# Optimization experiments

Hardware: AMD Instinct MI355X
Metric: run time of the kernel (lower is better)

Reference implementation:

```python
"""Hybrid decoder layer: sandwich-normalised parallel token mixers (Griffin RG-LRU branch + sliding-window GQA with attention sinks) merged by per-channel sigmoid gates, followed by a sandwich-normalised squared-ReLU MLP.

Inputs:  x (BATCH, SEQ, D_MODEL) float32, positions (BATCH, SEQ) int32, per-layer weights stacked on a leading DEPTH axis.
Output:  (BATCH, SEQ, D_MODEL).
"""
import jax, jax.numpy as jnp
from jax import lax
import numpy as np

D_MODEL = 2048
BATCH = 4
SEQ = 8192
DEPTH = 1

D_RNN = 2048
N_RNN_BLOCKS = 8
RNN_BLOCK = D_RNN // N_RNN_BLOCKS
CONV_WIDTH = 4
LRU_C = 8.0
N_Q_HEADS = 32
N_KV_HEADS = 4
HEAD_DIM = 64
Q_GROUP = N_Q_HEADS // N_KV_HEADS
WINDOW = 128
ATTN_BLOCK = 128
ROPE_THETA = 10000.0
D_FF = 4 * D_MODEL
RMS_EPS = 1e-6
NEG_INF = -1e30

IN_SPLITS = (D_RNN, D_RNN, N_Q_HEADS * HEAD_DIM, N_KV_HEADS * HEAD_DIM, N_KV_HEADS * HEAD_DIM, D_MODEL, D_MODEL)
IN_OFFSETS = tuple(int(o) for o in np.cumsum(IN_SPLITS)[:-1])
D_IN = int(sum(IN_SPLITS))


def rmsnorm(x, g):
    xf = x.astype(jnp.float32)
    y = xf * lax.rsqrt(jnp.mean(xf * xf, axis=-1, keepdims=True) + RMS_EPS)
    return (y * g.astype(jnp.float32)).astype(x.dtype)


def rope(x, positions):
    half = HEAD_DIM // 2
    inv_freq = ROPE_THETA ** (-jnp.arange(0, HEAD_DIM, 2, dtype=jnp.float32) / HEAD_DIM)
    ang = positions.astype(jnp.float32)[..., None] * inv_freq
    cos = jnp.cos(ang)[:, :, None, :]
    sin = jnp.sin(ang)[:, :, None, :]
    xf = x.astype(jnp.float32)
    x1, x2 = xf[..., :half], xf[..., half:]
    out = jnp.concatenate([x1 * cos - x2 * sin, x2 * cos + x1 * sin], axis=-1)
    return out.astype(x.dtype)


def causal_depthwise_conv(x, w, b):
    S = x.shape[1]
    xp = jnp.pad(x, ((0, 0), (CONV_WIDTH - 1, 0), (0, 0)))
    y = b
    for k in range(CONV_WIDTH):
        y = y + xp[:, k:k + S] * w[k]
    return y


def rg_lru(x, positions, w_a, b_a, w_x, b_x, lam):
    B, S, _ = x.shape
    xf = x.astype(jnp.float32)
    xb = xf.reshape(B, S, N_RNN_BLOCKS, RNN_BLOCK)
    r = jax.nn.sigmoid(jnp.einsum('bsni,nij->bsnj', xb, w_a.astype(jnp.float32)).reshape(B, S, D_RNN) + b_a)
    i = jax.nn.sigmoid(jnp.einsum('bsni,nij->bsnj', xb, w_x.astype(jnp.float32)).reshape(B, S, D_RNN) + b_x)
    log_a = -LRU_C * r * jax.nn.softplus(-lam.astype(jnp.float32))
    a = jnp.exp(log_a)
    mult = jnp.sqrt(-jnp.expm1(2.0 * log_a))
    reset = (positions == 0)[..., None]
    a = jnp.where(reset, 0.0, a)
    mult = jnp.where(reset, 1.0, mult)
    b = mult * (i * xf)

    def combine(left, right):
        a_l, b_l = left
        a_r, b_r = right
        return a_l * a_r, a_r * b_l + b_r

    _, h = lax.associative_scan(combine, (a, b), axis=1)
    return h.astype(x.dtype)


def sliding_window_sink_attention(q, k, v, sinks):
    B, S = q.shape[0], q.shape[1]
    T = ATTN_BLOCK
    NB = S // T
    scale = HEAD_DIM ** -0.5
    qb = q.reshape(B, NB, T, N_KV_HEADS, Q_GROUP, HEAD_DIM) * scale
    kb = k.reshape(B, NB, T, N_KV_HEADS, HEAD_DIM)
    vb = v.reshape(B, NB, T, N_KV_HEADS, HEAD_DIM)
    pad = ((0, 0), (1, 0), (0, 0), (0, 0), (0, 0))
    kk = jnp.concatenate([jnp.pad(kb, pad)[:, :-1], kb], axis=2)
    vv = jnp.concatenate([jnp.pad(vb, pad)[:, :-1], vb], axis=2)
    scores = jnp.einsum('bnqhgd,bnkhd->bnhgqk', qb, kk).astype(jnp.float32)
    qi = jnp.arange(T)[:, None]
    ki = jnp.arange(2 * T)[None, :]
    dist = qi + T - ki
    band = (dist >= 0) & (dist < WINDOW)
    not_pad = (jnp.arange(NB)[:, None, None] > 0) | (ki >= T)[None]
    valid = (band[None] & not_pad)[None, :, None, None]
    scores = jnp.where(valid, scores, NEG_INF)
    sink = sinks.astype(jnp.float32).reshape(N_KV_HEADS, Q_GROUP)[None, None, :, :, None, None]
    m = jnp.maximum(jnp.max(scores, axis=-1, keepdims=True), sink)
    p = jnp.exp(scores - m)
    denom = jnp.sum(p, axis=-1, keepdims=True) + jnp.exp(sink - m)
    probs = (p / denom).astype(v.dtype)
    out = jnp.einsum('bnhgqk,bnkhd->bnqhgd', probs, vv)
    return out.reshape(B, S, N_Q_HEADS * HEAD_DIM)


def setup_inputs(seed: int = 0) -> dict:
    key = jax.random.key(seed)
    ks = jax.random.split(key, 20)
    f32 = jnp.float32
    L = DEPTH

    def nrm(k, shape, scale):
        return jax.random.normal(k, shape, f32) * scale

    def gain(k):
        return 1.0 + 0.05 * jax.random.normal(k, (L, D_MODEL), f32)

    x = jax.random.normal(ks[0], (BATCH, SEQ, D_MODEL), f32)
    positions = jnp.broadcast_to(jnp.arange(SEQ, dtype=jnp.int32)[None, :], (BATCH, SEQ))
    u = jax.random.uniform(ks[9], (L, D_RNN), f32, 0.9, 0.999)
    a0 = u ** (1.0 / LRU_C)
    lru_lambda = jnp.log(a0) - jnp.log1p(-a0)
    return {
        "x": x,
        "positions": positions,
        "norm_mix_pre": gain(ks[1]),
        "w_in": nrm(ks[2], (L, D_MODEL, D_IN), D_MODEL ** -0.5),
        "conv_w": nrm(ks[3], (L, CONV_WIDTH, D_RNN), CONV_WIDTH ** -0.5),
        "conv_b": nrm(ks[4], (L, D_RNN), 0.01),
        "w_rg_a": nrm(ks[5], (L, N_RNN_BLOCKS, RNN_BLOCK, RNN_BLOCK), RNN_BLOCK ** -0.5),
        "b_rg_a": nrm(ks[6], (L, D_RNN), 0.01),
        "w_rg_x": nrm(ks[7], (L, N_RNN_BLOCKS, RNN_BLOCK, RNN_BLOCK), RNN_BLOCK ** -0.5),
        "b_rg_x": nrm(ks[8], (L, D_RNN), 0.01),
        "lru_lambda": lru_lambda,
        "attn_sinks": nrm(ks[10], (L, N_Q_HEADS), 0.5),
        "w_rnn_proj": nrm(ks[11], (L, D_RNN, D_MODEL), D_RNN ** -0.5),
        "w_attn_proj": nrm(ks[12], (L, N_Q_HEADS * HEAD_DIM, D_MODEL), (N_Q_HEADS * HEAD_DIM) ** -0.5),
        "w_out": nrm(ks[13], (L, D_MODEL, D_MODEL), D_MODEL ** -0.5),
        "norm_mix_post": gain(ks[14]),
        "norm_mlp_pre": gain(ks[15]),
        "w_mlp_up": nrm(ks[16], (L, D_MODEL, D_FF), D_MODEL ** -0.5),
        "w_mlp_down": nrm(ks[17], (L, D_FF, D_MODEL), D_FF ** -0.5),
        "norm_mlp_post": gain(ks[18]),
    }


def reference(x, positions, norm_mix_pre, w_in, conv_w, conv_b, w_rg_a, b_rg_a, w_rg_x, b_rg_x, lru_lambda, attn_sinks, w_rnn_proj, w_attn_proj, w_out, norm_mix_post, norm_mlp_pre, w_mlp_up, w_mlp_down, norm_mlp_post):
    B, S, _ = x.shape
    for l in range(DEPTH):
        h = rmsnorm(x, norm_mix_pre[l])
        proj = h @ w_in[l]
        xr, yr, q, k, v, g_rnn, g_attn = jnp.split(proj, IN_OFFSETS, axis=-1)
        xr = causal_depthwise_conv(xr, conv_w[l], conv_b[l])
        xr = rg_lru(xr, positions, w_rg_a[l], b_rg_a[l], w_rg_x[l], b_rg_x[l], lru_lambda[l])
        y_rnn = xr * jax.nn.gelu(yr)
        q = rope(q.reshape(B, S, N_Q_HEADS, HEAD_DIM), positions)
        k = rope(k.reshape(B, S, N_KV_HEADS, HEAD_DIM), positions)
        v = v.reshape(B, S, N_KV_HEADS, HEAD_DIM)
        y_att = sliding_window_sink_attention(q, k, v, attn_sinks[l])
        mix = jax.nn.sigmoid(g_rnn) * (y_rnn @ w_rnn_proj[l]) + jax.nn.sigmoid(g_attn) * (y_att @ w_attn_proj[l])
        x = x + rmsnorm(mix @ w_out[l], norm_mix_post[l])
        h = rmsnorm(x, norm_mlp_pre[l])
        u = jnp.square(jax.nn.relu(h @ w_mlp_up[l]))
        x = x + rmsnorm(u @ w_mlp_down[l], norm_mlp_post[l])
    return x
```

## Files before the change

kernel.hip:

```cpp
#include <hip/hip_runtime.h>
#include <hip/hip_cooperative_groups.h>
#include <cstdio>
#include <cstdint>
namespace cg = cooperative_groups;

#define LAS __attribute__((address_space(3)))
typedef unsigned short bf16_t;
typedef short bf16x8 __attribute__((ext_vector_type(8)));
typedef short s16x4 __attribute__((ext_vector_type(4)));
typedef float f32x4 __attribute__((ext_vector_type(4)));
typedef float f32x2 __attribute__((ext_vector_type(2)));
typedef float f32x16 __attribute__((ext_vector_type(16)));
typedef unsigned u32x4 __attribute__((ext_vector_type(4)));
typedef unsigned u32x2 __attribute__((ext_vector_type(2)));

constexpr int D_MODEL = 2048, BATCH = 4, SEQ = 8192, M_TOK = BATCH * SEQ;
constexpr int D_RNN = 2048, D_FF = 8192, D_IN = 10752;
constexpr int OFF_XR = 0, OFF_YR = 2048, OFF_Q = 4096, OFF_K = 6144, OFF_V = 6400, OFF_GR = 6656, OFF_GA = 8704;
constexpr float RMS_EPS = 1e-6f;
constexpr float LOG2E = 1.4426950408889634f;

constexpr size_t MiB = 1u << 20;
constexpr size_t WS_COS = 0, WS_SIN = 4 * MiB, WS_SUMA = 8 * MiB, WS_SUMB = 10 * MiB, WS_HIN = 12 * MiB;
constexpr size_t WS_WRGA = 14 * MiB, WS_WRGX = 15 * MiB, WS_WIN = 16 * MiB, WS_WRNN = 58 * MiB, WS_WATT = 66 * MiB, WS_WOUT = 74 * MiB;
constexpr size_t WS_WUP = 82 * MiB, WS_WDN = 114 * MiB, WS_P = 146 * MiB, WS_H = 818 * MiB, WS_U = 146 * MiB, WS_D = 658 * MiB, WS_CTL = 946 * MiB, WS_END = 947 * MiB;

constexpr int LDS_BYTES = 147456;

typedef __bf16 bf16x2_t __attribute__((ext_vector_type(2)));
__device__ __forceinline__ unsigned cvt_pk_bf16(float lo, float hi) { const f32x2 v = {lo, hi}; const bf16x2_t b = __builtin_convertvector(v, bf16x2_t); return __builtin_bit_cast(unsigned, b); }
__device__ __forceinline__ float bf2f(unsigned short b) { return __uint_as_float(((unsigned)b) << 16); }
__device__ __forceinline__ float bflo(unsigned w) { return __uint_as_float(w << 16); }
__device__ __forceinline__ float bfhi(unsigned w) { return __uint_as_float(w & 0xffff0000u); }
__device__ __forceinline__ float sigmoidf_(float v) { return __builtin_amdgcn_rcpf(1.0f + __builtin_amdgcn_exp2f(-v * LOG2E)); }
__device__ __forceinline__ float gelu_tanh(float v) { const float u = 1.5957691216057308f * (v + 0.044715f * v * v * v); return v * sigmoidf_(u); }
__device__ __forceinline__ float wave_sum(float v) {
#pragma unroll
    for (int o = 1; o < 64; o <<= 1) v += __shfl_xor(v, o);
    return v;
}

namespace pg8 {
// ... 26 lines not shown
#pragma unroll
            for (int m = 0; m < 4; ++m) { bf16_t* rowp = O + (size_t)(row0 + ai * HALF + m * 16) * ldc + col0;
#pragma unroll
                for (int bj = 0; bj < 2; ++bj) { f32x4 v0 = acc[ai][bj][m][0], v1 = acc[ai][bj][m][1];
#pragma unroll
                    for (int e = 0; e < 4; ++e) {
                        if (ACT == 1) { v0[e] = gelu_tanh(v0[e]); v1[e] = gelu_tanh(v1[e]); }
                        if (ACT == 2) { v0[e] = sigmoidf_(v0[e]); v1[e] = sigmoidf_(v1[e]); }
                        if (ACT == 3) { const float a0 = fmaxf(v0[e], 0.f), a1 = fmaxf(v1[e], 0.f); v0[e] = a0 * a0; v1[e] = a1 * a1; }
                    }
                    u32x4 w; w.x = cvt_pk_bf16(v0[0], v0[1]); w.y = cvt_pk_bf16(v0[2], v0[3]); w.z = cvt_pk_bf16(v1[0], v1[1]); w.w = cvt_pk_bf16(v1[2], v1[3]);
                    *(u32x4*)(rowp + bj * HALF) = w; } }
    }
    __device__ __forceinline__ void operator()(const f32x4 (&acc)[2][2][4][2], const Unit& u, int wr, int wc, int fr, int fq) const {
        if (mode == 3) { run<3>(acc, u, wr, wc, fr, fq); return; }
        const int seg = u.pn;
        if (seg >= 8 && seg < 16) run<1>(acc, u, wr, wc, fr, fq);
        else if (seg >= 26) run<2>(acc, u, wr, wc, fr, fq);
        else run<0>(acc, u, wr, wc, fr, fq);
    }
};
struct EpiGate {
    static constexpr bool PERM = true;
    bf16_t* G; const bf16_t* P; int ld;
    __device__ __forceinline__ void operator()(const f32x4 (&acc)[2][2][4][2], const Unit& u, int wr, int wc, int fr, int fq) const {
        const int row0 = u.pm * BM + wr * 64 + fr, col0 = u.pn * BM + wc * 32 + 8 * fq;
#pragma unroll
        for (int ai = 0; ai < 2; ++ai)
#pragma unroll
            for (int m = 0; m < 4; ++m) { const size_t ro = (size_t)(row0 + ai * HALF + m * 16) * ld + col0;
// ... 15 lines not shown
    __device__ __forceinline__ void operator()(const f32x4 (&acc)[2][2][4][2], const Unit& u, int wr, int wc, int fr, int fq) const {
        const int row0 = u.pm * BM + wr * 64 + fr, col0 = u.pn * BM + wc * 32 + 4 * fq;
#pragma unroll
        for (int ai = 0; ai < 2; ++ai)
#pragma unroll
            for (int m = 0; m < 4; ++m) { float* rowp = O + (size_t)(row0 + ai * HALF + m * 16) * ldc + col0;
#pragma unroll
                for (int bj = 0; bj < 2; ++bj)
#pragma unroll
                    for (int n = 0; n < 2; ++n) *(f32x4*)(rowp + bj * HALF + n * 16) = acc[ai][bj][m][n]; }
    }
};

template <class Epi>
__device__ __forceinline__ void gemm_phase(LAS unsigned char* lds, const Gemm g, const StaticOrder& S, const Epi& E) {
    const int tid = threadIdx.x, wid = __builtin_amdgcn_readfirstlane(tid >> 6), lane = tid & 63, wr = wid >> 2, wc = wid & 3, fr = lane & 15, fq = lane >> 4;
    const int K = g.K, nt = K / BK, lda = g.lda;
    unsigned voffA[2], voffB[2];
#pragma unroll
    for (int i = 0; i < 2; ++i) { int R, C; stage_rc(tid * 16 + i * 8192, R, C); const int Rb = Epi::PERM ? ((R & ~31) + perm32(R & 31)) : R;
        voffA[i] = (unsigned)(R * lda + C) * 2u; voffB[i] = (unsigned)(Rb * K + C) * 2u; }
    const size_t kstep = (size_t)(BK * 2);
    const size_t hstepA = (size_t)HALF * lda * 2, hstepB = (size_t)HALF * K * 2;
    const size_t tstepA = 2 * hstepA, tstepB = 2 * hstepB;
    const unsigned ldsw = (unsigned)wid * 1024u;
    const int aoff = lds_byte(wr * 64 + fr, fq * 8), boff = lds_byte(wc * 32 + fr, fq * 8);
#define PG8_SA(b, h) (((b) * 2 + (h)) * HTB)
#define PG8_SB(b, h) ((4 + (b) * 2 + (h)) * HTB)
#define PG8_STAGE(bufoff, gbase, voff) do { _Pragma("unroll") for (int _i = 0; _i < 2; ++_i) \
        __builtin_amdgcn_global_load_lds((const unsigned*)((const char*)(gbase) + (voff)[_i]), (LAS unsigned*)(lds + (bufoff) + ldsw + _i * 8192), 16, 0, 0); } while (0)
#define PG8_LDA(dst, b, h) do { _Pragma("unroll") for (int m = 0; m < 4; ++m) _Pragma("unroll") for (int k = 0; k < 2; ++k) dst[m][k] = *(const LAS bf16x8*)(lds + PG8_SA(b, h) + aoff + m * 2048 + k * 1024); } while (0)
// ... 89 lines not shown
    asm volatile("s_waitcnt lgkmcnt(0)" ::: "memory");
}

__device__ __forceinline__ void rms_row_to_bf16(const float* xrow, const float* g, bf16_t* orow, int lane) {
    const f32x4* xr = (const f32x4*)xrow + lane; const f32x4* gr = (const f32x4*)g + lane;
    f32x4 v[8]; float s = 0.f;
#pragma unroll
    for (int j = 0; j < 8; ++j) { v[j] = xr[64 * j]; s += (v[j].x * v[j].x + v[j].y * v[j].y) + (v[j].z * v[j].z + v[j].w * v[j].w); }
    const float rstd = 1.0f / sqrtf(wave_sum(s) * (1.f / D_MODEL) + RMS_EPS);
    u32x2* o8 = (u32x2*)orow + lane;
#pragma unroll
    for (int j = 0; j < 8; ++j) { const f32x4 gg = gr[64 * j]; u32x2 w; w.x = cvt_pk_bf16(v[j].x * rstd * gg.x, v[j].y * rstd * gg.y); w.y = cvt_pk_bf16(v[j].z * rstd * gg.z, v[j].w * rstd * gg.w); o8[64 * j] = w; }
}

constexpr int XC_LD = 264;
template <bool FINAL>
__device__ __forceinline__ void rnn_tile(const Args& a, LAS unsigned char* lds, int tile, int nblk) {
    const int tid = threadIdx.x, lane = tid & 63, w = __builtin_amdgcn_readfirstlane(tid >> 6), hi = lane >> 5, l32 = lane & 31;
    bf16_t* proj = (bf16_t*)(a.ws + WS_P);
    LAS bf16_t* xc = (LAS bf16_t*)lds;
    LAS unsigned* rmask = (LAS unsigned*)(lds + 128 * XC_LD * 2);
    const int tok0 = tile * 128, sidx0 = (tile & 63) * 128;
    {
        const int cgp = tid & 31, ts = tid >> 5, ch = nblk * 256 + cgp * 8;
        float wk[4][8], bb[8];
#pragma unroll
        for (int k = 0; k < 4; ++k) { const f32x4 w0 = *(const f32x4*)(a.conv_w + k * D_RNN + ch), w1 = *(const f32x4*)(a.conv_w + k * D_RNN + ch + 4);
            wk[k][0] = w0.x; wk[k][1] = w0.y; wk[k][2] = w0.z; wk[k][3] = w0.w; wk[k][4] = w1.x; wk[k][5] = w1.y; wk[k][6] = w1.z; wk[k][7] = w1.w; }
        { const f32x4 b0 = *(const f32x4*)(a.conv_b + ch), b1 = *(const f32x4*)(a.conv_b + ch + 4); bb[0] = b0.x; bb[1] = b0.y; bb[2] = b0.z; bb[3] = b0.w; bb[4] = b1.x; bb[5] = b1.y; bb[6] = b1.z; bb[7] = b1.w; }
        u32x4 raw[11];
#pragma unroll
        for (int j = 0; j < 11; ++j) { const int tl = ts * 8 + j - 3;
            if (sidx0 + tl >= 0) raw[j] = *(const u32x4*)(proj + (size_t)(tok0 + tl) * D_IN + OFF_XR + ch); else raw[j] = (u32x4){0u, 0u, 0u, 0u}; }
#pragma unroll
        for (int j = 0; j < 8; ++j) { float y[8];
#pragma unroll
            for (int e = 0; e < 8; ++e) y[e] = bb[e];
// ... 17 lines not shown
    bf16x8 fa[4], fx[4];
#pragma unroll
    for (int p = 0; p < 3; ++p) { fa[p] = *(const bf16x8*)(wa + 16 * p); fx[p] = *(const bf16x8*)(wx + 16 * p); }
#pragma unroll
    for (int kk = 0; kk < 16; ++kk) {
        if (kk + 3 < 16) { fa[(kk + 3) & 3] = *(const bf16x8*)(wa + 16 * (kk + 3)); fx[(kk + 3) & 3] = *(const bf16x8*)(wx + 16 * (kk + 3)); }
#pragma unroll
        for (int mb = 0; mb < 4; ++mb) {
            const bf16x8 af = *(const LAS bf16x8*)(xc + (32 * mb + l32) * XC_LD + 16 * kk + 8 * hi);
            ga[mb] = __builtin_amdgcn_mfma_f32_32x32x16_bf16(af, fa[kk & 3], ga[mb], 0, 0, 0);
            gx[mb] = __builtin_amdgcn_mfma_f32_32x32x16_bf16(af, fx[kk & 3], gx[mb], 0, 0, 0);
        }
    }
    const float bav = a.b_rg_a[c], bxv = a.b_rg_x[c];
    const float nsp = -8.0f * LOG2E * log1pf(expf(-a.lam[c]));
    float H = 0.f, Atot = 1.f;
    if (FINAL) H = ((const float*)(a.ws + WS_HIN))[(size_t)tile * D_RNN + c];
    bf16_t* yrp = proj + (size_t)tok0 * D_IN + OFF_YR + c;
#pragma unroll
    for (int mb = 0; mb < 4; ++mb) {
        const unsigned mw = rmask[mb];
        float av[16], bv[16];
#pragma unroll
        for (int i = 0; i < 16; ++i) {
            const int row = 8 * (i >> 2) + 4 * hi + (i & 3);
            const float r = sigmoidf_(ga[mb][i] + bav), ig = sigmoidf_(gx[mb][i] + bxv);
            float aa = __builtin_amdgcn_exp2f(nsp * r);
            float mult = sqrtf(fmaxf(fmaf(-aa, aa, 1.0f), 0.f));
            if ((mw >> row) & 1u) { aa = 0.f; mult = 1.f; }
            const float xv = bf2f(xc[(32 * mb + row) * XC_LD + cl]);
            av[i] = aa; bv[i] = mult * ig * xv;
        }
#pragma unroll
        for (int g = 0; g < 4; ++g) {
            const float As = (av[4 * g] * av[4 * g + 1]) * (av[4 * g + 2] * av[4 * g + 3]);
            const float Bs = ((bv[4 * g] * av[4 * g + 1] + bv[4 * g + 1]) * av[4 * g + 2] + bv[4 * g + 2]) * av[4 * g + 3] + bv[4 * g + 3];
            const float Ao = __shfl_xor(As, 32), Bo = __shfl_xor(Bs, 32);
            const float Alo = hi ? Ao : As, Blo = hi ? Bo : Bs, Ahi = hi ? As : Ao, Bhi = hi ? Bs : Bo;
            if (FINAL) {
                float hs = hi ? (H * Alo + Blo) : H;
#pragma unroll
                for (int j = 0; j < 4; ++j) { hs = av[4 * g + j] * hs + bv[4 * g + j];
                    const int row = 32 * mb + 8 * g + 4 * hi + j; bf16_t* p = yrp + (size_t)row * D_IN;
                    const float y = hs * bf2f(*p); *p = (bf16_t)(cvt_pk_bf16(y, 0.f) & 0xffffu); }
            }
            H = (H * Alo + Blo) * Ahi + Bhi;
            if (!FINAL) Atot *= Alo * Ahi;
        }
    }
    if (!FINAL && hi == 0) { ((float*)(a.ws + WS_SUMA))[(size_t)tile * D_RNN + c] = Atot; ((float*)(a.ws + WS_SUMB))[(size_t)tile * D_RNN + c] = H; }
    __syncthreads();
}

constexpr int KS_LD = 72, VT_LD = 264, VT_OFF = 256 * KS_LD * 2;
__device__ __forceinline__ void attn_item(const Args& a, LAS unsigned char* lds, int item) {
    const int tid = threadIdx.x, lane = tid & 63, w = __builtin_amdgcn_readfirstlane(tid >> 6), hi = lane >> 5, l32 = lane & 31;
    const int b = item >> 8, nb = (item >> 2) & 63, hk = item & 3;
    bf16_t* proj = (bf16_t*)(a.ws + WS_P);
    const float* tcos = (const float*)(a.ws + WS_COS); const float* tsin = (const float*)(a.ws + WS_SIN);
    LAS bf16_t* Ks = (LAS bf16_t*)lds; LAS bf16_t* Vt = (LAS bf16_t*)(lds + VT_OFF);
    const int tok0 = b * SEQ + nb * 128;
    {
        const int key = tid >> 1, part = tid & 1;
        if (nb == 0 && key < 128) {
            const u32x4 z = (u32x4){0u, 0u, 0u, 0u};
            *(LAS u32x4*)(Ks + key * KS_LD + 16 * part) = z; *(LAS u32x4*)(Ks + key * KS_LD + 16 * part + 8) = z;
            *(LAS u32x4*)(Ks + key * KS_LD + 32 + 16 * part) = z; *(LAS u32x4*)(Ks + key * KS_LD + 32 + 16 * part + 8) = z;
#pragma unroll
            for (int e = 0; e < 32; ++e) Vt[(32 * part + e) * VT_LD + key] = 0;
        } else {
            const int tok = tok0 - 128 + key;
// ... 17 lines not shown
            wv.x = cvt_pk_bf16(o2[8], o2[9]); wv.y = cvt_pk_bf16(o2[10], o2[11]); wv.z = cvt_pk_bf16(o2[12], o2[13]); wv.w = cvt_pk_bf16(o2[14], o2[15]); *(LAS u32x4*)(Ks + key * KS_LD + 32 + 16 * part + 8) = wv;
            const bf16_t* vsrc = proj + (size_t)tok * D_IN + OFF_V + hk * 64 + 32 * part;
#pragma unroll
            for (int q4 = 0; q4 < 4; ++q4) { const u32x4 vv = *(const u32x4*)(vsrc + 8 * q4); LAS bf16_t* vd = Vt + (32 * part + 8 * q4) * VT_LD + key;
                vd[0 * VT_LD] = (bf16_t)(vv.x & 0xffffu); vd[1 * VT_LD] = (bf16_t)(vv.x >> 16); vd[2 * VT_LD] = (bf16_t)(vv.y & 0xffffu); vd[3 * VT_LD] = (bf16_t)(vv.y >> 16);
                vd[4 * VT_LD] = (bf16_t)(vv.z & 0xffffu); vd[5 * VT_LD] = (bf16_t)(vv.z >> 16); vd[6 * VT_LD] = (bf16_t)(vv.w & 0xffffu); vd[7 * VT_LD] = (bf16_t)(vv.w >> 16); }
        }
    }
    __syncthreads();
    const int hq = hk * 8 + w;
    const float sink2 = a.sinks[hq] * LOG2E;
    const float CS = 0.125f * LOG2E;
#pragma unroll 1
    for (int qq = 0; qq < 4; ++qq) {
        const int tokq = tok0 + 32 * qq + l32;
        bf16_t* qsrc = proj + (size_t)tokq * D_IN + OFF_Q + hq * 64;
        bf16x8 qf[4];
        {
            u32x4 raw[4];
#pragma unroll
            for (int dd = 0; dd < 4; ++dd) raw[dd] = *(const u32x4*)(qsrc + 16 * dd + 8 * hi);
#pragma unroll
            for (int d2 = 0; d2 < 2; ++d2) {
                const float* cp = tcos + (size_t)tokq * 32 + 16 * d2 + 8 * hi; const float* sp = tsin + (size_t)tokq * 32 + 16 * d2 + 8 * hi;
                const f32x4 c0 = *(const f32x4*)cp, c1 = *(const f32x4*)(cp + 4), s0 = *(const f32x4*)sp, s1 = *(const f32x4*)(sp + 4);
                const float cs[8] = {c0.x, c0.y, c0.z, c0.w, c1.x, c1.y, c1.z, c1.w}, sn[8] = {s0.x, s0.y, s0.z, s0.w, s1.x, s1.y, s1.z, s1.w};
                const u32x4 r1 = raw[d2], r2 = raw[d2 + 2];
                const float x1[8] = {bflo(r1.x), bfhi(r1.x), bflo(r1.y), bfhi(r1.y), bflo(r1.z), bfhi(r1.z), bflo(r1.w), bfhi(r1.w)};
                const float x2[8] = {bflo(r2.x), bfhi(r2.x), bflo(r2.y), bfhi(r2.y), bflo(r2.z), bfhi(r2.z), bflo(r2.w), bfhi(r2.w)};
                float o1[8], o2[8];
#pragma unroll
// ... 45 lines not shown
#pragma unroll
        for (int kbi = 0; kbi < 5; ++kbi)
#pragma unroll
            for (int j2 = 0; j2 < 2; ++j2)
#pragma unroll
                for (int db = 0; db < 2; ++db) {
                    const LAS bf16_t* vp = Vt + (32 * db + l32) * VT_LD + 32 * (qq + kbi) + 16 * j2 + 4 * hi;
                    const s16x4 lo = *(const LAS s16x4*)vp, hh = *(const LAS s16x4*)(vp + 8);
                    const bf16x8 vf = (bf16x8){lo[0], lo[1], lo[2], lo[3], hh[0], hh[1], hh[2], hh[3]};
                    o[db] = __builtin_amdgcn_mfma_f32_32x32x16_bf16(vf, pk[kbi][j2], o[db], 0, 0, 0);
                }
#pragma unroll
        for (int db = 0; db < 2; ++db)
#pragma unroll
            for (int g = 0; g < 4; ++g) { u32x2 wv; wv.x = cvt_pk_bf16(o[db][4 * g] * inv, o[db][4 * g + 1] * inv); wv.y = cvt_pk_bf16(o[db][4 * g + 2] * inv, o[db][4 * g + 3] * inv);
                *(u32x2*)(qsrc + 32 * db + 8 * g + 4 * hi) = wv; }
    }
    __syncthreads();
}

__device__ __forceinline__ void grid_barrier(unsigned* ctr, unsigned target) {
    asm volatile("s_waitcnt vmcnt(0) lgkmcnt(0)" ::: "memory");
    __syncthreads();
    if (threadIdx.x == 0) {
        __builtin_amdgcn_fence(__ATOMIC_RELEASE, "agent");
        asm volatile("s_waitcnt vmcnt(0)" ::: "memory");
        __hip_atomic_fetch_add(ctr, 1u, __ATOMIC_RELAXED, __HIP_MEMORY_SCOPE_AGENT);
        while (__hip_atomic_load(ctr, __ATOMIC_RELAXED, __HIP_MEMORY_SCOPE_AGENT) < target) __builtin_amdgcn_s_sleep(2);
        __builtin_amdgcn_fence(__ATOMIC_ACQUIRE, "agent");
        asm volatile("s_waitcnt vmcnt(0)" ::: "memory");
    }
    __syncthreads();
}
#define GRID_SYNC() do { ++bar_k; grid_barrier(bar_ctr, bar_k * (unsigned)gridDim.x); } while (0)
__global__ void __launch_bounds__(512, 2) fwd_megakernel(Args a) {
    extern __shared__ __attribute__((aligned(16))) unsigned char lds_raw[];
    LAS unsigned char* lds = (LAS unsigned char*)lds_raw;
    cg::grid_group grid = cg::this_grid();
    const int tid = threadIdx.x, lane = tid & 63, wave = __builtin_amdgcn_readfirstlane(tid >> 6);
    const int G = gridDim.x, bx = blockIdx.x;
    const int gw = bx * 8 + wave, NGW = G * 8;
    bf16_t* proj = (bf16_t*)(a.ws + WS_P);
    bf16_t* Hb = (bf16_t*)(a.ws + WS_H);
    unsigned* bar_ctr = (unsigned*)(a.ws + WS_CTL); unsigned bar_k = 0;
    grid.sync();

    {
        LAS float* scr = (LAS float*)(lds + wave * 16384);
        constexpr int I_IN = (D_MODEL / 64) * (D_IN / 32), I_SQ = (2048 / 64) * (2048 / 32), I_UP = (D_MODEL / 64) * (D_FF / 32), I_DN = (D_FF / 64) * (D_MODEL / 32), I_RG = 8 * 32;
        constexpr int NITEMS = I_IN + 3 * I_SQ + I_UP + I_DN + 2 * I_RG;
        for (int it = gw; it < NITEMS; it += NGW) {
            int r = it;
            if (r < I_IN) { p0_transpose_item(a.w_in, D_MODEL, D_IN, (bf16_t*)(a.ws + WS_WIN), scr, r, lane); continue; } r -= I_IN;
            if (r < I_SQ) { p0_transpose_item(a.w_rnn, 2048, 2048, (bf16_t*)(a.ws + WS_WRNN), scr, r, lane); continue; } r -= I_SQ;
            if (r < I_SQ) { p0_transpose_item(a.w_attn, 2048, 2048, (bf16_t*)(a.ws + WS_WATT), scr, r, lane); continue; } r -= I_SQ;
            if (r < I_SQ) { p0_transpose_item(a.w_out, 2048, 2048, (bf16_t*)(a.ws + WS_WOUT), scr, r, lane); continue; } r -= I_SQ;
            if (r < I_UP) { p0_transpose_item(a.w_up, D_MODEL, D_FF, (bf16_t*)(a.ws + WS_WUP), scr, r, lane); continue; } r -= I_UP;
            if (r < I_DN) { p0_transpose_item(a.w_down, D_FF, D_MODEL, (bf16_t*)(a.ws + WS_WDN), scr, r, lane); continue; } r -= I_DN;
            if (r < I_RG) { const int nb = r >> 5; p0_transpose_item(a.w_rg_a + (size_t)nb * 65536, 256, 256, (bf16_t*)(a.ws + WS_WRGA) + (size_t)nb * 65536, scr, r & 31, lane); continue; } r -= I_RG;
            { const int nb = r >> 5; p0_transpose_item(a.w_rg_x + (size_t)nb * 65536, 256, 256, (bf16_t*)(a.ws + WS_WRGX) + (size_t)nb * 65536, scr, r & 31, lane); }
        }
        for (int m = gw; m < M_TOK; m += NGW) rms_row_to_bf16(a.x + (size_t)m * D_MODEL, a.g_pre, Hb + (size_t)m * D_MODEL, lane);
        float* tcos = (float*)(a.ws + WS_COS); float* tsin = (float*)(a.ws + WS_SIN);
        for (int i = bx * 512 + tid; i < M_TOK * 32; i += G * 512) {
            const int tok = i >> 5, f = i & 31;
            const float inv_freq = exp2f(-(float)f * (13.287712379549449f / 32.0f));
            const float ang = (float)a.pos[tok] * inv_freq;
            float sv, cv; sincosf(ang, &sv, &cv); tcos[i] = cv; tsin[i] = sv;
        }
    }
    GRID_SYNC();
    {
        pg8::Gemm g{Hb, (const bf16_t*)(a.ws + WS_WIN), M_TOK, D_IN, D_MODEL, D_MODEL}; pg8::StaticOrder S; S.init(M_TOK, D_IN, G, bx);
        pg8::EpiBf16 E{proj, D_IN, 0};
        pg8::gemm_phase<pg8::EpiBf16>(lds, g, S, E);
    }
    GRID_SYNC();
    for (int it = bx; it < 256 * 8; it += G) rnn_tile<false>(a, lds, it >> 3, it & 7);
    GRID_SYNC();
    {
        if (tid < 32) {
            const int gi = bx * 32 + tid;
            if (gi < BATCH * D_RNN) {
                const int b = gi / D_RNN, ch = gi % D_RNN;
                const float* sa = (const float*)(a.ws + WS_SUMA) + (size_t)b * 64 * D_RNN + ch; const float* sb = (const float*)(a.ws + WS_SUMB) + (size_t)b * 64 * D_RNN + ch;
                float* hin = (float*)(a.ws + WS_HIN) + (size_t)b * 64 * D_RNN + ch;
                float H = 0.f;
                for (int j0 = 0; j0 < 64; j0 += 8) {
                    float av[8], bv[8];
#pragma unroll
                    for (int j = 0; j < 8; ++j) { av[j] = sa[(size_t)(j0 + j) * D_RNN]; bv[j] = sb[(size_t)(j0 + j) * D_RNN]; }
#pragma unroll
                    for (int j = 0; j < 8; ++j) { hin[(size_t)(j0 + j) * D_RNN] = H; H = H * av[j] + bv[j]; }
                }
            }
        }
        for (int it = bx; it < 1024; it += G) attn_item(a, lds, it);
    }
    GRID_SYNC();
    for (int it = bx; it < 256 * 8; it += G) rnn_tile<true>(a, lds, it >> 3, it & 7);
    GRID_SYNC();
    {
        pg8::StaticOrder S; S.init(M_TOK, D_MODEL, G, bx);
        { pg8::Gemm g{proj + OFF_YR, (const bf16_t*)(a.ws + WS_WRNN), M_TOK, D_MODEL, D_RNN, D_IN};
          pg8::EpiGate E{proj + OFF_GR, nullptr, D_IN}; pg8::gemm_phase<pg8::EpiGate>(lds, g, S, E); }
        { pg8::Gemm g{proj + OFF_Q, (const bf16_t*)(a.ws + WS_WATT), M_TOK, D_MODEL, 2048, D_IN};
          pg8::EpiGate E{proj + OFF_GA, proj + OFF_GR, D_IN}; pg8::gemm_phase<pg8::EpiGate>(lds, g, S, E); }
    }
    GRID_SYNC();
    {
        pg8::Gemm g{proj + OFF_GA, (const bf16_t*)(a.ws + WS_WOUT), M_TOK, D_MODEL, D_MODEL, D_IN}; pg8::StaticOrder S; S.init(M_TOK, D_MODEL, G, bx);
        pg8::EpiF32 E{a.out, D_MODEL}; pg8::gemm_phase<pg8::EpiF32>(lds, g, S, E);
    }
    GRID_SYNC();
    for (int m = gw; m < M_TOK; m += NGW) {
        f32x4* tr = (f32x4*)(a.out + (size_t)m * D_MODEL) + lane; const f32x4* xr = (const f32x4*)(a.x + (size_t)m * D_MODEL) + lane;
        const f32x4* g1 = (const f32x4*)a.g_post + lane; const f32x4* g2 = (const f32x4*)a.g_mlp_pre + lane;
        f32x4 v[8]; float s = 0.f;
#pragma unroll
        for (int j = 0; j < 8; ++j) { v[j] = tr[64 * j]; s += (v[j].x * v[j].x + v[j].y * v[j].y) + (v[j].z * v[j].z + v[j].w * v[j].w); }
        const float rstd = 1.0f / sqrtf(wave_sum(s) * (1.f / D_MODEL) + RMS_EPS);
        float s2 = 0.f;
#pragma unroll
        for (int j = 0; j < 8; ++j) { const f32x4 xx = xr[64 * j], gg = g1[64 * j]; v[j] = xx + v[j] * rstd * gg; tr[64 * j] = v[j]; s2 += (v[j].x * v[j].x + v[j].y * v[j].y) + (v[j].z * v[j].z + v[j].w * v[j].w); }
        const float rstd2 = 1.0f / sqrtf(wave_sum(s2) * (1.f / D_MODEL) + RMS_EPS);
        u32x2* o8 = (u32x2*)(Hb + (size_t)m * D_MODEL) + lane;
#pragma unroll
        for (int j = 0; j < 8; ++j) { const f32x4 gg = g2[64 * j]; u32x2 w; w.x = cvt_pk_bf16(v[j].x * rstd2 * gg.x, v[j].y * rstd2 * gg.y); w.y = cvt_pk_bf16(v[j].z * rstd2 * gg.z, v[j].w * rstd2 * gg.w); o8[64 * j] = w; }
    }
    GRID_SYNC();
    {
        pg8::Gemm g{Hb, (const bf16_t*)(a.ws + WS_WUP), M_TOK, D_FF, D_MODEL, D_MODEL}; pg8::StaticOrder S; S.init(M_TOK, D_FF, G, bx);
        pg8::EpiBf16 E{(bf16_t*)(a.ws + WS_U), D_FF, 3}; pg8::gemm_phase<pg8::EpiBf16>(lds, g, S, E);
    }
    GRID_SYNC();
    {
        pg8::Gemm g{(const bf16_t*)(a.ws + WS_U), (const bf16_t*)(a.ws + WS_WDN), M_TOK, D_MODEL, D_FF, D_FF}; pg8::StaticOrder S; S.init(M_TOK, D_MODEL, G, bx);
        pg8::EpiF32 E{(float*)(a.ws + WS_D), D_MODEL}; pg8::gemm_phase<pg8::EpiF32>(lds, g, S, E);
    }
    GRID_SYNC();
    for (int m = gw; m < M_TOK; m += NGW) {
        f32x4* orow = (f32x4*)(a.out + (size_t)m * D_MODEL) + lane; const f32x4* dr = (const f32x4*)((const float*)(a.ws + WS_D) + (size_t)m * D_MODEL) + lane;
        const f32x4* g1 = (const f32x4*)a.g_mlp_post + lane;
        f32x4 v[8]; float s = 0.f;
#pragma unroll
        for (int j = 0; j < 8; ++j) { v[j] = dr[64 * j]; s += (v[j].x * v[j].x + v[j].y * v[j].y) + (v[j].z * v[j].z + v[j].w * v[j].w); }
        const float rstd = 1.0f / sqrtf(wave_sum(s) * (1.f / D_MODEL) + RMS_EPS);
#pragma unroll
        for (int j = 0; j < 8; ++j) { const f32x4 gg = g1[64 * j]; orow[64 * j] = orow[64 * j] + v[j] * rstd * gg; }
    }
}

extern "C" void kernel_launch(void* const* d_in, const int* in_sizes, int n_in, void* d_out, int out_size, void* d_ws, size_t ws_size, hipStream_t stream) {
    static int grid_blocks = 0;
    if (grid_blocks == 0) {
        if (n_in != 20 || in_sizes[0] != M_TOK * D_MODEL || out_size != M_TOK * D_MODEL || ws_size < WS_END) {
            fprintf(stderr, "kernel_launch: unexpected shapes: n_in %d in0 %d out %d ws %zu (need %zu)\n", n_in, n_in > 0 ? in_sizes[0] : -1, out_size, ws_size, (size_t)WS_END); grid_blocks = -1; return; }
        int dev = 0, cus = 0, per_cu = 0;
        (void)hipGetDevice(&dev);
        (void)hipDeviceGetAttribute(&cus, hipDeviceAttributeMultiprocessorCount, dev);
        if (hipFuncSetAttribute((const void*)fwd_megakernel, hipFuncAttributeMaxDynamicSharedMemorySize, LDS_BYTES) != hipSuccess) fprintf(stderr, "kernel_launch: hipFuncSetAttribute failed\n");
// ... 17 lines not shown
```

Before: 5.030 ms.

## Replace second RNN scan pass with fixup, store GEMM outputs in bf16

The second full RG-LRU scan pass is replaced. The first pass now also records per-token cumulative decay times gate in a scratch buffer, and a cheap elementwise fixup adds the carried-in state afterwards. Attention output goes to a separate contiguous buffer instead of overwriting q in the wide projection buffer. The out-projection and MLP-down GEMMs write bf16 instead of fp32 to cut epilogue and norm-pass traffic, at some cost in precision. Repeat-count macros for phase timing are also added; they default to one.

After: 4.784 ms. 4.9% less time.

```diff
diff --git a/kernel.hip b/kernel.hip
--- a/kernel.hip
+++ b/kernel.hip
@@ -26,6 +26,18 @@
 constexpr size_t WS_WUP = 82 * MiB, WS_WDN = 114 * MiB, WS_P = 146 * MiB, WS_H = 818 * MiB, WS_U = 146 * MiB, WS_D = 658 * MiB, WS_CTL = 946 * MiB, WS_END = 947 * MiB;
 
 constexpr int LDS_BYTES = 147456;
+#ifndef REP_G
+#define REP_G 1
+#endif
+#ifndef REP_A
+#define REP_A 1
+#endif
+#ifndef REP_B
+#define REP_B 1
+#endif
+#ifndef REP_C
+#define REP_C 1
+#endif
 
 typedef __bf16 bf16x2_t __attribute__((ext_vector_type(2)));
 __device__ __forceinline__ unsigned cvt_pk_bf16(float lo, float hi) { const f32x2 v = {lo, hi}; const bf16x2_t b = __builtin_convertvector(v, bf16x2_t); return __builtin_bit_cast(unsigned, b); }
@@ -82,6 +94,7 @@
     }
     __device__ __forceinline__ void operator()(const f32x4 (&acc)[2][2][4][2], const Unit& u, int wr, int wc, int fr, int fq) const {
         if (mode == 3) { run<3>(acc, u, wr, wc, fr, fq); return; }
+        if (mode == 4) { run<0>(acc, u, wr, wc, fr, fq); return; }
         const int seg = u.pn;
         if (seg >= 8 && seg < 16) run<1>(acc, u, wr, wc, fr, fq);
         else if (seg >= 26) run<2>(acc, u, wr, wc, fr, fq);
@@ -127,7 +140,8 @@
 
 template <class Epi>
 __device__ __forceinline__ void gemm_phase(LAS unsigned char* lds, const Gemm g, const StaticOrder& S, const Epi& E) {
-    const int tid = threadIdx.x, wid = __builtin_amdgcn_readfirstlane(tid >> 6), lane = tid & 63, wr = wid >> 2, wc = wid & 3, fr = lane & 15, fq = lane >> 4;
+    int tid_ = threadIdx.x; asm volatile("" : "+v"(tid_));
+    const int tid = tid_, wid = __builtin_amdgcn_readfirstlane(tid >> 6), lane = tid & 63, wr = wid >> 2, wc = wid & 3, fr = lane & 15, fq = lane >> 4;
     const int K = g.K, nt = K / BK, lda = g.lda;
     unsigned voffA[2], voffB[2];
 #pragma unroll
@@ -247,13 +261,19 @@
 }
 
 constexpr int XC_LD = 264;
-template <bool FINAL>
+constexpr int XC_BYTES = 128 * XC_LD * 2;
 __device__ __forceinline__ void rnn_tile(const Args& a, LAS unsigned char* lds, int tile, int nblk) {
-    const int tid = threadIdx.x, lane = tid & 63, w = __builtin_amdgcn_readfirstlane(tid >> 6), hi = lane >> 5, l32 = lane & 31;
+    int tid_ = threadIdx.x; asm volatile("" : "+v"(tid_));
+    const int tid = tid_, lane = tid & 63, w = __builtin_amdgcn_readfirstlane(tid >> 6), hi = lane >> 5, l32 = lane & 31;
     bf16_t* proj = (bf16_t*)(a.ws + WS_P);
+    bf16_t* qbuf = (bf16_t*)a.out;
     LAS bf16_t* xc = (LAS bf16_t*)lds;
-    LAS unsigned* rmask = (LAS unsigned*)(lds + 128 * XC_LD * 2);
+    LAS bf16_t* yg = (LAS bf16_t*)(lds + XC_BYTES);
+    LAS unsigned* rmask = (LAS unsigned*)(lds + 2 * XC_BYTES);
     const int tok0 = tile * 128, sidx0 = (tile & 63) * 128;
+#pragma unroll
+    for (int i = 0; i < 8; ++i) { const int p = tid + 512 * i, row = p >> 5, c16 = p & 31;
+        *(LAS u32x4*)(yg + row * XC_LD + c16 * 8) = *(const u32x4*)(proj + (size_t)(tok0 + row) * D_IN + OFF_YR + nblk * 256 + c16 * 8); }
     {
         const int cgp = tid & 31, ts = tid >> 5, ch = nblk * 256 + cgp * 8;
         float wk[4][8], bb[8];
@@ -301,9 +321,7 @@
     }
     const float bav = a.b_rg_a[c], bxv = a.b_rg_x[c];
     const float nsp = -8.0f * LOG2E * log1pf(expf(-a.lam[c]));
-    float H = 0.f, Atot = 1.f;
-    if (FINAL) H = ((const float*)(a.ws + WS_HIN))[(size_t)tile * D_RNN + c];
-    bf16_t* yrp = proj + (size_t)tok0 * D_IN + OFF_YR + c;
+    float H = 0.f, C = 1.f;
 #pragma unroll
     for (int mb = 0; mb < 4; ++mb) {
         const unsigned mw = rmask[mb];
@@ -324,24 +342,42 @@
             const float Bs = ((bv[4 * g] * av[4 * g + 1] + bv[4 * g + 1]) * av[4 * g + 2] + bv[4 * g + 2]) * av[4 * g + 3] + bv[4 * g + 3];
             const float Ao = __shfl_xor(As, 32), Bo = __shfl_xor(Bs, 32);
             const float Alo = hi ? Ao : As, Blo = hi ? Bo : Bs, Ahi = hi ? As : Ao, Bhi = hi ? Bs : Bo;
-            if (FINAL) {
-                float hs = hi ? (H * Alo + Blo) : H;
-#pragma unroll
-                for (int j = 0; j < 4; ++j) { hs = av[4 * g + j] * hs + bv[4 * g + j];
-                    const int row = 32 * mb + 8 * g + 4 * hi + j; bf16_t* p = yrp + (size_t)row * D_IN;
-                    const float y = hs * bf2f(*p); *p = (bf16_t)(cvt_pk_bf16(y, 0.f) & 0xffffu); }
-            }
-            H = (H * Alo + Blo) * Ahi + Bhi;
-            if (!FINAL) Atot *= Alo * Ahi;
-        }
-    }
-    if (!FINAL && hi == 0) { ((float*)(a.ws + WS_SUMA))[(size_t)tile * D_RNN + c] = Atot; ((float*)(a.ws + WS_SUMB))[(size_t)tile * D_RNN + c] = H; }
+            float hs = hi ? (H * Alo + Blo) : H, cs = hi ? (C * Alo) : C;
+#pragma unroll
+            for (int j = 0; j < 4; ++j) { hs = av[4 * g + j] * hs + bv[4 * g + j]; cs *= av[4 * g + j];
+                const int li = (32 * mb + 8 * g + 4 * hi + j) * XC_LD + cl;
+                const float gy = bf2f(yg[li]);
+                xc[li] = (bf16_t)(cvt_pk_bf16(hs * gy, 0.f) & 0xffffu); yg[li] = (bf16_t)(cvt_pk_bf16(cs * gy, 0.f) & 0xffffu); }
+            H = (H * Alo + Blo) * Ahi + Bhi; C *= Alo * Ahi;
+        }
+    }
+    if (hi == 0) { ((float*)(a.ws + WS_SUMA))[(size_t)tile * D_RNN + c] = C; ((float*)(a.ws + WS_SUMB))[(size_t)tile * D_RNN + c] = H; }
     __syncthreads();
+#pragma unroll
+    for (int i = 0; i < 8; ++i) { const int p = tid + 512 * i, row = p >> 5, c16 = p & 31;
+        *(u32x4*)(proj + (size_t)(tok0 + row) * D_IN + OFF_YR + nblk * 256 + c16 * 8) = *(const LAS u32x4*)(xc + row * XC_LD + c16 * 8);
+        *(u32x4*)(qbuf + (size_t)(tok0 + row) * D_RNN + nblk * 256 + c16 * 8) = *(const LAS u32x4*)(yg + row * XC_LD + c16 * 8); }
+    __syncthreads();
+}
+__device__ __forceinline__ void rnn_fixup(const Args& a, int bx, int G) {
+    bf16_t* proj = (bf16_t*)(a.ws + WS_P); const bf16_t* qbuf = (const bf16_t*)a.out; const float* hin = (const float*)(a.ws + WS_HIN);
+    int tid_ = threadIdx.x; asm volatile("" : "+v"(tid_));
+    for (int idx = bx * 512 + tid_; idx < M_TOK * 256; idx += G * 512) {
+        const int row = idx >> 8, c8 = (idx & 255) * 8, tile = row >> 7;
+        bf16_t* pp = proj + (size_t)row * D_IN + OFF_YR + c8;
+        const u32x4 p = *(const u32x4*)pp, q = *(const u32x4*)(qbuf + (size_t)row * D_RNN + c8);
+        const f32x4 h0 = *(const f32x4*)(hin + (size_t)tile * D_RNN + c8), h1 = *(const f32x4*)(hin + (size_t)tile * D_RNN + c8 + 4);
+        u32x4 o;
+        o.x = cvt_pk_bf16(bflo(p.x) + bflo(q.x) * h0.x, bfhi(p.x) + bfhi(q.x) * h0.y); o.y = cvt_pk_bf16(bflo(p.y) + bflo(q.y) * h0.z, bfhi(p.y) + bfhi(q.y) * h0.w);
+        o.z = cvt_pk_bf16(bflo(p.z) + bflo(q.z) * h1.x, bfhi(p.z) + bfhi(q.z) * h1.y); o.w = cvt_pk_bf16(bflo(p.w) + bflo(q.w) * h1.z, bfhi(p.w) + bfhi(q.w) * h1.w);
+        *(u32x4*)pp = o;
+    }
 }
 
 constexpr int KS_LD = 72, VT_LD = 264, VT_OFF = 256 * KS_LD * 2;
 __device__ __forceinline__ void attn_item(const Args& a, LAS unsigned char* lds, int item) {
-    const int tid = threadIdx.x, lane = tid & 63, w = __builtin_amdgcn_readfirstlane(tid >> 6), hi = lane >> 5, l32 = lane & 31;
+    int tid_ = threadIdx.x; asm volatile("" : "+v"(tid_));
+    const int tid = tid_, lane = tid & 63, w = __builtin_amdgcn_readfirstlane(tid >> 6), hi = lane >> 5, l32 = lane & 31;
     const int b = item >> 8, nb = (item >> 2) & 63, hk = item & 3;
     bf16_t* proj = (bf16_t*)(a.ws + WS_P);
     const float* tcos = (const float*)(a.ws + WS_COS); const float* tsin = (const float*)(a.ws + WS_SIN);
@@ -389,7 +425,8 @@
 #pragma unroll 1
     for (int qq = 0; qq < 4; ++qq) {
         const int tokq = tok0 + 32 * qq + l32;
-        bf16_t* qsrc = proj + (size_t)tokq * D_IN + OFF_Q + hq * 64;
+        const bf16_t* qsrc = proj + (size_t)tokq * D_IN + OFF_Q + hq * 64;
+        bf16_t* osrc = (bf16_t*)(a.ws + WS_H) + (size_t)tokq * 2048 + hq * 64;
         bf16x8 qf[4];
         {
             u32x4 raw[4];
@@ -465,7 +502,7 @@
         for (int db = 0; db < 2; ++db)
 #pragma unroll
             for (int g = 0; g < 4; ++g) { u32x2 wv; wv.x = cvt_pk_bf16(o[db][4 * g] * inv, o[db][4 * g + 1] * inv); wv.y = cvt_pk_bf16(o[db][4 * g + 2] * inv, o[db][4 * g + 3] * inv);
-                *(u32x2*)(qsrc + 32 * db + 8 * g + 4 * hi) = wv; }
+                *(u32x2*)(osrc + 32 * db + 8 * g + 4 * hi) = wv; }
     }
     __syncthreads();
 }
@@ -496,6 +533,7 @@
     unsigned* bar_ctr = (unsigned*)(a.ws + WS_CTL); unsigned bar_k = 0;
     grid.sync();
 
+    for (int rep_ = 0; rep_ < REP_A; ++rep_) {
     {
         LAS float* scr = (LAS float*)(lds + wave * 16384);
         constexpr int I_IN = (D_MODEL / 64) * (D_IN / 32), I_SQ = (2048 / 64) * (2048 / 32), I_UP = (D_MODEL / 64) * (D_FF / 32), I_DN = (D_FF / 64) * (D_MODEL / 32), I_RG = 8 * 32;
@@ -521,14 +559,20 @@
         }
     }
     GRID_SYNC();
+    }
+    for (int rep_ = 0; rep_ < REP_G; ++rep_) {
     {
         pg8::Gemm g{Hb, (const bf16_t*)(a.ws + WS_WIN), M_TOK, D_IN, D_MODEL, D_MODEL}; pg8::StaticOrder S; S.init(M_TOK, D_IN, G, bx);
         pg8::EpiBf16 E{proj, D_IN, 0};
         pg8::gemm_phase<pg8::EpiBf16>(lds, g, S, E);
     }
     GRID_SYNC();
-    for (int it = bx; it < 256 * 8; it += G) rnn_tile<false>(a, lds, it >> 3, it & 7);
-    GRID_SYNC();
+    }
+    for (int rep_ = 0; rep_ < REP_B; ++rep_) {
+    for (int it = bx; it < 256 * 8; it += G) rnn_tile(a, lds, it >> 3, it & 7);
+    GRID_SYNC();
+    }
+    for (int rep_ = 0; rep_ < REP_C; ++rep_) {
     {
         if (tid < 32) {
             const int gi = bx * 32 + tid;
@@ -549,27 +593,31 @@
         for (int it = bx; it < 1024; it += G) attn_item(a, lds, it);
     }
     GRID_SYNC();
-    for (int it = bx; it < 256 * 8; it += G) rnn_tile<true>(a, lds, it >> 3, it & 7);
+    }
+    rnn_fixup(a, bx, G);
     GRID_SYNC();
     {
         pg8::StaticOrder S; S.init(M_TOK, D_MODEL, G, bx);
         { pg8::Gemm g{proj + OFF_YR, (const bf16_t*)(a.ws + WS_WRNN), M_TOK, D_MODEL, D_RNN, D_IN};
           pg8::EpiGate E{proj + OFF_GR, nullptr, D_IN}; pg8::gemm_phase<pg8::EpiGate>(lds, g, S, E); }
-        { pg8::Gemm g{proj + OFF_Q, (const bf16_t*)(a.ws + WS_WATT), M_TOK, D_MODEL, 2048, D_IN};
+        { pg8::Gemm g{Hb, (const bf16_t*)(a.ws + WS_WATT), M_TOK, D_MODEL, 2048, 2048};
           pg8::EpiGate E{proj + OFF_GA, proj + OFF_GR, D_IN}; pg8::gemm_phase<pg8::EpiGate>(lds, g, S, E); }
     }
     GRID_SYNC();
+    for (int rep_ = 0; rep_ < REP_G; ++rep_) {
     {
         pg8::Gemm g{proj + OFF_GA, (const bf16_t*)(a.ws + WS_WOUT), M_TOK, D_MODEL, D_MODEL, D_IN}; pg8::StaticOrder S; S.init(M_TOK, D_MODEL, G, bx);
-        pg8::EpiF32 E{a.out, D_MODEL}; pg8::gemm_phase<pg8::EpiF32>(lds, g, S, E);
-    }
-    GRID_SYNC();
+        pg8::EpiBf16 E{proj + OFF_XR, D_IN, 4}; pg8::gemm_phase<pg8::EpiBf16>(lds, g, S, E);
+    }
+    GRID_SYNC();
+    }
     for (int m = gw; m < M_TOK; m += NGW) {
         f32x4* tr = (f32x4*)(a.out + (size_t)m * D_MODEL) + lane; const f32x4* xr = (const f32x4*)(a.x + (size_t)m * D_MODEL) + lane;
+        const u32x2* tb = (const u32x2*)(proj + (size_t)m * D_IN + OFF_XR) + lane;
         const f32x4* g1 = (const f32x4*)a.g_post + lane; const f32x4* g2 = (const f32x4*)a.g_mlp_pre + lane;
         f32x4 v[8]; float s = 0.f;
 #pragma unroll
-        for (int j = 0; j < 8; ++j) { v[j] = tr[64 * j]; s += (v[j].x * v[j].x + v[j].y * v[j].y) + (v[j].z * v[j].z + v[j].w * v[j].w); }
+        for (int j = 0; j < 8; ++j) { const u32x2 t2 = tb[64 * j]; v[j] = (f32x4){bflo(t2.x), bfhi(t2.x), bflo(t2.y), bfhi(t2.y)}; s += (v[j].x * v[j].x + v[j].y * v[j].y) + (v[j].z * v[j].z + v[j].w * v[j].w); }
         const float rstd = 1.0f / sqrtf(wave_sum(s) * (1.f / D_MODEL) + RMS_EPS);
         float s2 = 0.f;
 #pragma unroll
@@ -580,22 +628,26 @@
         for (int j = 0; j < 8; ++j) { const f32x4 gg = g2[64 * j]; u32x2 w; w.x = cvt_pk_bf16(v[j].x * rstd2 * gg.x, v[j].y * rstd2 * gg.y); w.y = cvt_pk_bf16(v[j].z * rstd2 * gg.z, v[j].w * rstd2 * gg.w); o8[64 * j] = w; }
     }
     GRID_SYNC();
+    for (int rep_ = 0; rep_ < REP_G; ++rep_) {
     {
         pg8::Gemm g{Hb, (const bf16_t*)(a.ws + WS_WUP), M_TOK, D_FF, D_MODEL, D_MODEL}; pg8::StaticOrder S; S.init(M_TOK, D_FF, G, bx);
         pg8::EpiBf16 E{(bf16_t*)(a.ws + WS_U), D_FF, 3}; pg8::gemm_phase<pg8::EpiBf16>(lds, g, S, E);
     }
     GRID_SYNC();
+    }
+    for (int rep_ = 0; rep_ < REP_G; ++rep_) {
     {
         pg8::Gemm g{(const bf16_t*)(a.ws + WS_U), (const bf16_t*)(a.ws + WS_WDN), M_TOK, D_MODEL, D_FF, D_FF}; pg8::StaticOrder S; S.init(M_TOK, D_MODEL, G, bx);
-        pg8::EpiF32 E{(float*)(a.ws + WS_D), D_MODEL}; pg8::gemm_phase<pg8::EpiF32>(lds, g, S, E);
-    }
-    GRID_SYNC();
+        pg8::EpiBf16 E{(bf16_t*)(a.ws + WS_D), D_MODEL, 4}; pg8::gemm_phase<pg8::EpiBf16>(lds, g, S, E);
+    }
+    GRID_SYNC();
+    }
     for (int m = gw; m < M_TOK; m += NGW) {
-        f32x4* orow = (f32x4*)(a.out + (size_t)m * D_MODEL) + lane; const f32x4* dr = (const f32x4*)((const float*)(a.ws + WS_D) + (size_t)m * D_MODEL) + lane;
+        f32x4* orow = (f32x4*)(a.out + (size_t)m * D_MODEL) + lane; const u32x2* dr = (const u32x2*)((const bf16_t*)(a.ws + WS_D) + (size_t)m * D_MODEL) + lane;
         const f32x4* g1 = (const f32x4*)a.g_mlp_post + lane;
         f32x4 v[8]; float s = 0.f;
 #pragma unroll
-        for (int j = 0; j < 8; ++j) { v[j] = dr[64 * j]; s += (v[j].x * v[j].x + v[j].y * v[j].y) + (v[j].z * v[j].z + v[j].w * v[j].w); }
+        for (int j = 0; j < 8; ++j) { const u32x2 t2 = dr[64 * j]; v[j] = (f32x4){bflo(t2.x), bfhi(t2.x), bflo(t2.y), bfhi(t2.y)}; s += (v[j].x * v[j].x + v[j].y * v[j].y) + (v[j].z * v[j].z + v[j].w * v[j].w); }
         const float rstd = 1.0f / sqrtf(wave_sum(s) * (1.f / D_MODEL) + RMS_EPS);
 #pragma unroll
         for (int j = 0; j < 8; ++j) { const f32x4 gg = g1[64 * j]; orow[64 * j] = orow[64 * j] + v[j] * rstd * gg; }
```
